# Performance work log

Hardware: AMD Instinct MI355X
Metric: run time of the kernel (lower is better)

The kernel has to match this reference:

```python
import math
import jax
import jax.numpy as jnp
from jax import lax

D_MODEL = 1024
BATCH = 2
SEQ = 16384
DEPTH = 2

GRID_W = 64
CTX_LEN = 256
HEAD_DIM = 64
N_BRANCH = 4
BRANCH_W = D_MODEL // N_BRANCH
BLOCK = 128
WINDOW = 128
ROPE_THETA = 10000.0
EPS = 1e-6
D_FF = 2816
N_SUB = 3
POOL_WINDOWS = (2, 4, 8, 16)
POOL_GROUP = BRANCH_W // len(POOL_WINDOWS)
WIN_HEADS = BRANCH_W // HEAD_DIM
WIN_KV_HEADS = WIN_HEADS // 2
GLB_HEADS = BRANCH_W // HEAD_DIM
GLB_KV_HEADS = GLB_HEADS // 2
SSM_GROUP = 16
SSM_GROUPS = BRANCH_W // SSM_GROUP
SSM_STATE = 64

O_KB = 0
O_VB = O_KB + WIN_KV_HEADS * HEAD_DIM
O_UC = O_VB + WIN_KV_HEADS * HEAD_DIM
O_KD = O_UC + BRANCH_W
O_VD = O_KD + GLB_KV_HEADS * HEAD_DIM
CTX_COLS = O_VD + GLB_KV_HEADS * HEAD_DIM
O_QB = CTX_COLS
O_QD = O_QB + WIN_HEADS * HEAD_DIM
O_XA = O_QD + GLB_HEADS * HEAD_DIM
O_GATE = O_XA + BRANCH_W
IN_W = O_GATE + N_BRANCH * D_MODEL


def rms_norm(x, g):
    x32 = x.astype(jnp.float32)
    y = x32 * lax.rsqrt(jnp.mean(x32 * x32, axis=-1, keepdims=True) + EPS)
    return (y * g.astype(jnp.float32)).astype(x.dtype)


def modulate(h, shift, scale):
    return h * (1.0 + scale) + shift


def swiglu(h, w_in, w_out):
    gate, up = jnp.split(h @ w_in, 2, axis=-1)
    return (jax.nn.silu(gate) * up) @ w_out


def split_heads(z, n_heads):
    return z.reshape(z.shape[:-1] + (n_heads, HEAD_DIM))


def rope_tables(rows):
    n_freq = HEAD_DIM // 4
    row = jnp.repeat(jnp.arange(rows), GRID_W)
    col = jnp.tile(jnp.arange(GRID_W), rows)
    inv = ROPE_THETA ** (-jnp.arange(n_freq, dtype=jnp.float32) / n_freq)
    ang = jnp.stack([row, col], axis=-1).astype(jnp.float32)[..., None] * inv
    return jnp.cos(ang), jnp.sin(ang)


def apply_rope(x, cos, sin):
    xs = x.astype(jnp.float32).reshape(x.shape[:-1] + (2, 2, HEAD_DIM // 4))
    x1, x2 = xs[..., 0, :], xs[..., 1, :]
    c = cos[None, :, None]
    s = sin[None, :, None]
    out = jnp.stack([x1 * c - x2 * s, x2 * c + x1 * s], axis=-2)
    return out.reshape(x.shape).astype(x.dtype)


def multi_scale_pool(xa, w_pool, pool_scale):
    b, n, _ = xa.shape
    xg = xa.astype(jnp.float32).reshape(b, n, len(POOL_WINDOWS), POOL_GROUP)
    csum = jnp.concatenate([jnp.zeros((b, 1, len(POOL_WINDOWS), POOL_GROUP), jnp.float32),
                            jnp.cumsum(xg, axis=1)], axis=1)
    t = jnp.arange(n)
    pooled = []
    for gi, w in enumerate(POOL_WINDOWS):
        lo = jnp.clip(t - w // 2, 0, n)
        hi = jnp.clip(t - w // 2 + w, 0, n)
        cg = csum[:, :, gi]
        pooled.append((cg[:, hi] - cg[:, lo]) / (hi - lo).astype(jnp.float32)[:, None])
    diff = jnp.stack(pooled, axis=2) - xg
    y = jnp.einsum('bngc,gcd->bngd', diff, w_pool.astype(jnp.float32))
    return (y.reshape(b, n, BRANCH_W) * pool_scale.astype(jnp.float32)).astype(xa.dtype)


def window_attention(q, k, v, kc, vc, sink):
    b, n, h, dh = q.shape
    kvh = k.shape[2]
    g = h // kvh
    nb = n // BLOCK
    n_ctx = kc.shape[1]
    qb = q.reshape(b, nb, BLOCK, kvh, g, dh)
    pad = ((0, 0), (BLOCK, BLOCK), (0, 0), (0, 0))

    def band(z):
        zp = jnp.pad(z, pad).reshape(b, nb + 2, BLOCK, kvh, dh)
        return jnp.concatenate([zp[:, :-2], zp[:, 1:-1], zp[:, 2:]], axis=2)

    kw, vw = band(k), band(v)
    scale = dh ** -0.5
    s_lat = jnp.einsum('bnqhgd,bnkhd->bnhgqk', qb, kw, preferred_element_type=jnp.float32) * scale
    rel = (jnp.arange(3 * BLOCK)[None, :] - BLOCK) - jnp.arange(BLOCK)[:, None]
    kpos = jnp.arange(nb)[:, None] * BLOCK - BLOCK + jnp.arange(3 * BLOCK)[None, :]
    mask = (jnp.abs(rel) <= WINDOW)[None] & ((kpos >= 0) & (kpos < n))[:, None, :]
    s_lat = jnp.where(mask[None, :, None, None], s_lat, -jnp.inf)
    s_ctx = jnp.einsum('bnqhgd,bchd->bnhgqc', qb, kc, preferred_element_type=jnp.float32) * scale
    sink_col = jnp.broadcast_to(sink.astype(jnp.float32).reshape(1, 1, kvh, g, 1, 1), s_lat.shape[:-1] + (1,))
    p = jax.nn.softmax(jnp.concatenate([s_lat, s_ctx, sink_col], axis=-1), axis=-1)
    p_lat = p[..., :3 * BLOCK].astype(v.dtype)
    p_ctx = p[..., 3 * BLOCK:3 * BLOCK + n_ctx].astype(v.dtype)
    o = (jnp.einsum('bnhgqk,bnkhd->bnqhgd', p_lat, vw)
         + jnp.einsum('bnhgqc,bchd->bnqhgd', p_ctx, vc))
    return o.reshape(b, n, h * dh)


def context_attention(q, k, v, sink):
    b, c, h, dh = q.shape
    kvh = k.shape[2]
    g = h // kvh
    s = jnp.einsum('bqhgd,bkhd->bhgqk', q.reshape(b, c, kvh, g, dh), k,
                   preferred_element_type=jnp.float32) * dh ** -0.5
    if sink is not None:
        sink_col = jnp.broadcast_to(sink.astype(jnp.float32).reshape(1, kvh, g, 1, 1), s.shape[:-1] + (1,))
        s = jnp.concatenate([s, sink_col], axis=-1)
    p = jax.nn.softmax(s, axis=-1)[..., :k.shape[1]]
    o = jnp.einsum('bhgqk,bkhd->bqhgd', p.astype(v.dtype), v)
    return o.reshape(b, c, h * dh)


def global_attention(q, k_all, v_all):
    b, n, h, dh = q.shape
    kvh = k_all.shape[2]
    g = h // kvh
    nb = n // BLOCK
    qb = jnp.moveaxis(q.reshape(b, nb, BLOCK, kvh, g, dh), 1, 0)
    scale = dh ** -0.5

    def one_block(qblk):
        s = jnp.einsum('bqhgd,bkhd->bhgqk', qblk, k_all, preferred_element_type=jnp.float32) * scale
        p = jax.nn.softmax(s, axis=-1)
        return jnp.einsum('bhgqk,bkhd->bqhgd', p.astype(v_all.dtype), v_all)

    o = lax.map(one_block, qb)
    return jnp.moveaxis(o, 0, 1).reshape(b, n, h * dh)


def s5_discretize(a_re, a_im, log_dt, b_re, b_im):
    lam = lax.complex(a_re.astype(jnp.float32), a_im.astype(jnp.float32))
    dt = jnp.exp(log_dt.astype(jnp.float32))[:, None]
    lam_bar = jnp.exp(lam * dt)
    b_mat = lax.complex(b_re.astype(jnp.float32), b_im.astype(jnp.float32))
    return lam_bar, ((lam_bar - 1.0) / lam)[..., None] * b_mat


def _ssm_combine(e_i, e_j):
    a_i, b_i = e_i
    a_j, b_j = e_j
    return a_j * a_i, a_j * b_i + b_j


def s5_scan(u, lam_bar, b_bar, h0):
    bu = jnp.einsum('btgh,gph->btgp', u.astype(jnp.complex64), b_bar)
    bu = bu.at[:, 0].add(lam_bar * h0)
    a = jnp.broadcast_to(lam_bar, bu.shape)
    _, states = lax.associative_scan(_ssm_combine, (a, bu), axis=1)
    return states


def s5_readout(states, c_re, c_im):
    return (jnp.einsum('btgp,ghp->btgh', states.real, c_re.astype(jnp.float32))
            - jnp.einsum('btgp,ghp->btgh', states.imag, c_im.astype(jnp.float32)))


def s5_output(y, u, d_skip, w_glu):
    b, n = y.shape[:2]
    y = (y + d_skip.astype(jnp.float32).reshape(SSM_GROUPS, SSM_GROUP) * u).reshape(b, n, BRANCH_W)
    z = jax.nn.gelu(y) @ w_glu.astype(jnp.float32)
    return z[..., :BRANCH_W] * jax.nn.sigmoid(z[..., BRANCH_W:])


def maybe_flip(z, rev):
    return jnp.flip(z, axis=1) if rev else z


def s5_branch(u_lat, u_ctx, a_re, a_im, log_dt, b_re, b_im, c_re, c_im, d_skip, w_glu, with_ctx_out):
    b, n, _ = u_lat.shape
    ul = u_lat.astype(jnp.float32).reshape(b, n, SSM_GROUPS, SSM_GROUP)
    uc = u_ctx.astype(jnp.float32).reshape(b, u_ctx.shape[1], SSM_GROUPS, SSM_GROUP)
    h_zero = jnp.zeros((b, SSM_GROUPS, SSM_STATE), jnp.complex64)
    ys_lat, ys_ctx = [], []
    for d in range(2):
        rev = d == 1
        lam_bar, b_bar = s5_discretize(a_re[d], a_im[d], log_dt[d], b_re[d], b_im[d])
        st_ctx = s5_scan(maybe_flip(uc, rev), lam_bar, b_bar, h_zero)
        st_lat = s5_scan(maybe_flip(ul, rev), lam_bar, b_bar, st_ctx[:, -1])
        ys_lat.append(maybe_flip(s5_readout(st_lat, c_re[d], c_im[d]), rev))
        if with_ctx_out:
            ys_ctx.append(maybe_flip(s5_readout(st_ctx, c_re[d], c_im[d]), rev))
    y_lat = s5_output(ys_lat[0] + ys_lat[1], ul, d_skip, w_glu).astype(u_lat.dtype)
    if not with_ctx_out:
        return y_lat, None
    y_ctx = s5_output(ys_ctx[0] + ys_ctx[1], uc, d_skip, w_glu).astype(u_ctx.dtype)
    return y_lat, y_ctx


def merge_branches(branches, gate_logits, w_branch, w_out):
    g = jax.nn.sigmoid(gate_logits.reshape(gate_logits.shape[:-1] + (N_BRANCH, D_MODEL)))
    terms = [g[..., k, :] * (y_k @ w_branch[k]) for k, y_k in enumerate(branches)]
    return sum(terms[1:], terms[0]) @ w_out


def token_mixer(h, hc, cos, sin, w_in, sink, qk_g, pool_w, pool_scale, a_re, a_im, log_dt,
                b_re, b_im, c_re, c_im, d_skip, w_glu, w_branch, w_out, with_ctx_out):
    p = h @ w_in
    pc = hc @ (w_in if with_ctx_out else w_in[:, :CTX_COLS])
    q_g, k_g = qk_g[0], qk_g[1]
    k_win_c = split_heads(pc[..., O_KB:O_VB], WIN_KV_HEADS)
    v_win_c = split_heads(pc[..., O_VB:O_UC], WIN_KV_HEADS)
    k_glb_c = rms_norm(split_heads(pc[..., O_KD:O_VD], GLB_KV_HEADS), k_g)
    v_glb_c = split_heads(pc[..., O_VD:CTX_COLS], GLB_KV_HEADS)
    y_a = multi_scale_pool(p[..., O_XA:O_GATE], pool_w, pool_scale)
    q_win = apply_rope(split_heads(p[..., O_QB:O_QD], WIN_HEADS), cos, sin)
    k_win = apply_rope(split_heads(p[..., O_KB:O_VB], WIN_KV_HEADS), cos, sin)
    v_win = split_heads(p[..., O_VB:O_UC], WIN_KV_HEADS)
    y_b = window_attention(q_win, k_win, v_win, k_win_c, v_win_c, sink)
    y_c, y_c_ctx = s5_branch(p[..., O_UC:O_KD], pc[..., O_UC:O_KD], a_re, a_im, log_dt,
                             b_re, b_im, c_re, c_im, d_skip, w_glu, with_ctx_out)
    q_glb = apply_rope(rms_norm(split_heads(p[..., O_QD:O_XA], GLB_HEADS), q_g), cos, sin)
    k_glb = apply_rope(rms_norm(split_heads(p[..., O_KD:O_VD], GLB_KV_HEADS), k_g), cos, sin)
    v_glb = split_heads(p[..., O_VD:CTX_COLS], GLB_KV_HEADS)
    y_d = global_attention(q_glb, jnp.concatenate([k_glb_c, k_glb], axis=1),
                           jnp.concatenate([v_glb_c, v_glb], axis=1))
    y = merge_branches((y_a, y_b, y_c, y_d), p[..., O_GATE:], w_branch, w_out)
    if not with_ctx_out:
# ... rest of the reference not shown
```

## Files before the change

kernel.hip:

```cpp
#include <hip/hip_cooperative_groups.h>
#include <hip/hip_runtime.h>
#include <cstdio>
#include <cstdint>
namespace pg8 {
#define PG8_LAS __attribute__((address_space(3)))
typedef unsigned short bf16_t;
typedef short bf16x8 __attribute__((ext_vector_type(8)));
typedef float f32x4 __attribute__((ext_vector_type(4)));
typedef unsigned u32x4 __attribute__((ext_vector_type(4)));
constexpr int BM = 256, BK = 64, HALF = 128, HTB = HALF * BK * 2  , STAGE_BYTES = 8 * HTB, NXCD = 8, WGM = 8;

__host__ __device__ __forceinline__ int lds_byte(int r, int c) { const int st = (r >> 4) * 2 + (c >> 5), rr = r & 15, cc = c & 31, ob = rr * 64 + cc * 2; return st * 1024 + (ob ^ (((ob >> 9) & 1) << 5)); }
__host__ __device__ __forceinline__ void stage_rc(int b, int& R, int& C) { const int st = b / 1024, sb = b % 1024, swz = sb ^ (((sb >> 9) & 1) << 5); R = (st >> 1) * 16 + swz / 64; C = (st & 1) * 32 + (swz % 64) / 2; }
__host__ __device__ __forceinline__ int perm32(int rho) { const int n = rho >> 4, i = rho & 15; return 8 * (i >> 2) + 4 * n + (i & 3); }

struct Unit { int pm, pn; };
struct Gemm { const bf16_t* A; const bf16_t* Bt; int M, N, K; };

struct StaticOrder {
    int nM, nN, nwg, G, c;
    __host__ __device__ void init(int M, int N, int G_, int c_) { nM = M / BM; nN = N / BM; nwg = nM * nN; G = G_; c = c_; }
    __host__ __device__ bool next(int i, Unit& u) const {
        const long L = (long)i * G + c; if (L >= nwg) return false;
        int wgid = (int)L; { const int q = nwg / NXCD, r = nwg % NXCD, xcd = wgid % NXCD, off = wgid / NXCD; wgid = (xcd < r ? xcd * (q + 1) : r * (q + 1) + (xcd - r) * q) + off; }
        const int nig = WGM * nN, gid = wgid / nig, fm = gid * WGM, gsz = (nM - fm) < WGM ? (nM - fm) : WGM;
        u.pm = fm + ((wgid % nig) % gsz); u.pn = (wgid % nig) / gsz; return true;
    }
    __device__ __forceinline__ void a_ready(const Unit&) const {}
    __device__ __forceinline__ void done(const Unit&) const {}
};

typedef float f32x2cv __attribute__((ext_vector_type(2))); typedef __bf16 bf16x2cv __attribute__((ext_vector_type(2)));
__device__ __forceinline__ unsigned cvt_pk_bf16(float lo, float hi) { f32x2cv v = {lo, hi}; bf16x2cv b = __builtin_convertvector(v, bf16x2cv); return __builtin_bit_cast(unsigned, b); }
typedef float f32x2 __attribute__((ext_vector_type(2)));
template <class Epi, class Sched, bool ALIGN_EPI = false, bool SP2 = false>
__device__ __forceinline__ void gemm_phase(PG8_LAS unsigned char* lds, const Gemm g, const Sched& S, const Epi& E, int tid) {
    float zf = 0.f; asm volatile("" : "+v"(zf));
    const int wid = __builtin_amdgcn_readfirstlane(tid >> 6), lane = tid & 63, wr = wid >> 2, wc = wid & 3, fr = lane & 15, fq = lane >> 4;
    const int K = g.K, nt = K / BK;
    unsigned voffA[2], voffB[2];
#pragma unroll
    for (int i = 0; i < 2; ++i) { int R, C; stage_rc(tid * 16 + i * 8192, R, C); const int Rb = Epi::PERM ? ((R & ~31) + perm32(R & 31)) : R;
        voffA[i] = (unsigned)(R * K + C) * 2u; voffB[i] = (unsigned)(Rb * K + C) * 2u; }
    const size_t kstep = (size_t)(BK * 2);
    const size_t hstep = (size_t)HALF * K * 2;
    const size_t tstep = 2 * hstep;
    const unsigned ldsw = (unsigned)wid * 1024u;
    const int aoff = lds_byte(wr * 64 + fr, fq * 8), boff = lds_byte(wc * 32 + fr, fq * 8);
#define PG8_SA(b, h) (((b) * 2 + (h)) * HTB)
#define PG8_SB(b, h) ((4 + (b) * 2 + (h)) * HTB)
#define PG8_STAGE(bufoff, gbase, voff) do { _Pragma("unroll") for (int _i = 0; _i < 2; ++_i) \
        __builtin_amdgcn_global_load_lds((const unsigned*)((const char*)(gbase) + (voff)[_i]), (PG8_LAS unsigned*)(lds + (bufoff) + ldsw + _i * 8192), 16, 0, 0); } while (0)
#define PG8_LDA(dst, b, h) do { _Pragma("unroll") for (int m = 0; m < 4; ++m) _Pragma("unroll") for (int k = 0; k < 2; ++k) dst[m][k] = *(const PG8_LAS bf16x8*)(lds + PG8_SA(b, h) + aoff + m * 2048 + k * 1024); } while (0)
#define PG8_LDB(dst, b, h) do { _Pragma("unroll") for (int n = 0; n < 2; ++n) _Pragma("unroll") for (int k = 0; k < 2; ++k) dst[n][k] = *(const PG8_LAS bf16x8*)(lds + PG8_SB(b, h) + boff + n * 2048 + k * 1024); } while (0)
#define PG8_MMA(ai, bj, At, Bt) do { __builtin_amdgcn_s_setprio(1); _Pragma("unroll") for (int m = 0; m < 4; ++m) _Pragma("unroll") for (int n = 0; n < 2; ++n) _Pragma("unroll") for (int k = 0; k < 2; ++k) \
        acc[ai][bj][m][n] = __builtin_amdgcn_mfma_f32_16x16x32_bf16(Bt[n][k], At[m][k], acc[ai][bj][m][n], 0, 0, 0); __builtin_amdgcn_s_setprio(0); } while (0)
#define PG8_WAIT_V(n) asm volatile("s_waitcnt vmcnt(" #n ")" ::: "memory")
#define PG8_WAIT_L(n) asm volatile("s_waitcnt lgkmcnt(" #n ")" ::: "memory")
#define PG8_BAR __builtin_amdgcn_s_barrier()
#define PG8_SCHED __builtin_amdgcn_sched_barrier(0)
    Unit cur, nxt; int ui = 0;
    if (!S.next(0, cur)) return;
    f32x4 acc[2][2][4][2];
#pragma unroll
    for (int a = 0; a < 2; ++a)
#pragma unroll
        for (int b = 0; b < 2; ++b)
#pragma unroll
            for (int m = 0; m < 4; ++m)
#pragma unroll
                for (int n = 0; n < 2; ++n) acc[a][b][m][n] = (f32x4){zf, zf, zf, zf};
    bf16x8 At[4][2], B0[2][2], B1[2][2];
    const char* cA = (const char*)g.A + (size_t)cur.pm * tstep; const char* cB = (const char*)g.Bt + (size_t)cur.pn * tstep;
    S.a_ready(cur);
    if constexpr (SP2) {
        PG8_STAGE(PG8_SB(0, 0), cB, voffB); PG8_STAGE(PG8_SB(0, 1), cB + hstep, voffB); PG8_STAGE(PG8_SA(0, 0), cA, voffA); PG8_STAGE(PG8_SA(0, 1), cA + hstep, voffA);
        if (wr == 1) PG8_BAR;
        PG8_WAIT_V(2); PG8_BAR;
        PG8_STAGE(PG8_SB(1, 0), cB + kstep, voffB); PG8_STAGE(PG8_SA(1, 0), cA + kstep, voffA); PG8_STAGE(PG8_SB(1, 1), cB + hstep + kstep, voffB);
        PG8_WAIT_V(6); PG8_BAR;
    } else {
        PG8_STAGE(PG8_SB(0, 0), cB, voffB); PG8_STAGE(PG8_SA(0, 0), cA, voffA); PG8_STAGE(PG8_SB(0, 1), cB + hstep, voffB); PG8_STAGE(PG8_SA(0, 1), cA + hstep, voffA);
        if (wr == 1) PG8_BAR;
        PG8_WAIT_V(4); PG8_BAR;
        PG8_STAGE(PG8_SB(1, 0), cB + kstep, voffB); PG8_STAGE(PG8_SA(1, 0), cA + kstep, voffA); PG8_STAGE(PG8_SB(1, 1), cB + hstep + kstep, voffB);
        PG8_WAIT_V(6); PG8_BAR;
    }
    for (;;) {
        const bool has_next = S.next(ui + 1, nxt);
        const char* nA = has_next ? (const char*)g.A + (size_t)nxt.pm * tstep : cA; const char* nB = has_next ? (const char*)g.Bt + (size_t)nxt.pn * tstep : cB;
#pragma nounroll
        for (int t = 0; t < nt; t += 2) {
            const bool last = (t == nt - 2);
            const char* a1 = cA + (size_t)(t + 1) * kstep;
            const char* a2 = last ? nA : cA + (size_t)(t + 2) * kstep; const char* b2 = last ? nB : cB + (size_t)(t + 2) * kstep;
            const char* a3 = a2 + kstep; const char* b3 = b2 + kstep;
            if (last && has_next) S.a_ready(nxt);
            if constexpr (SP2) {
            PG8_LDB(B0, 0, 0); PG8_LDB(B1, 0, 1); PG8_SCHED; PG8_LDA(At, 0, 0); PG8_STAGE(PG8_SA(1, 1), a1 + hstep, voffA);
            PG8_WAIT_V(8); PG8_WAIT_L(0); PG8_BAR; PG8_MMA(0, 0, At, B0); PG8_MMA(0, 1, At, B1); PG8_BAR; PG8_SCHED;
            PG8_LDA(At, 0, 1); PG8_STAGE(PG8_SB(0, 0), b2, voffB); PG8_STAGE(PG8_SB(0, 1), b2 + hstep, voffB); PG8_STAGE(PG8_SA(0, 0), a2, voffA);
            PG8_WAIT_V(8); PG8_WAIT_L(0); PG8_BAR; PG8_MMA(1, 0, At, B0); PG8_MMA(1, 1, At, B1); PG8_BAR; PG8_SCHED;
            PG8_LDB(B0, 1, 0); PG8_LDB(B1, 1, 1); PG8_SCHED; PG8_LDA(At, 1, 0); PG8_STAGE(PG8_SA(0, 1), a2 + hstep, voffA);
            PG8_WAIT_V(8); PG8_WAIT_L(0); PG8_BAR; PG8_MMA(0, 0, At, B0); PG8_MMA(0, 1, At, B1); PG8_BAR; PG8_SCHED;
            PG8_LDA(At, 1, 1); PG8_STAGE(PG8_SB(1, 0), b3, voffB); PG8_STAGE(PG8_SB(1, 1), b3 + hstep, voffB); PG8_STAGE(PG8_SA(1, 0), a3, voffA);
            PG8_WAIT_V(8); PG8_WAIT_L(0); PG8_BAR; PG8_MMA(1, 0, At, B0); PG8_MMA(1, 1, At, B1); PG8_BAR; PG8_SCHED;
            } else {
            PG8_LDB(B0, 0, 0); PG8_SCHED; PG8_LDA(At, 0, 0); PG8_STAGE(PG8_SA(1, 1), a1 + hstep, voffA);
            PG8_WAIT_L(8); PG8_BAR; PG8_WAIT_L(0); PG8_MMA(0, 0, At, B0); PG8_BAR; PG8_SCHED;
            PG8_LDB(B1, 0, 1); PG8_STAGE(PG8_SB(0, 0), b2, voffB);
            PG8_BAR; PG8_WAIT_L(0); PG8_MMA(0, 1, At, B1); PG8_BAR;
            PG8_LDA(At, 0, 1); PG8_STAGE(PG8_SA(0, 0), a2, voffA);
            PG8_BAR; PG8_WAIT_L(0); PG8_MMA(1, 0, At, B0); PG8_BAR; PG8_SCHED;
// ... 425 lines not shown
};
__device__ __forceinline__ float gelu_tanh(float x) { const float y = 0.7978845608028654f * (x + 0.044715f * x * x * x); return x * sigm(2.0f * y); }
struct EpiS5Y { static constexpr bool PERM = true, AFTER_DRAIN = false; bf16_t* Gb;
    __device__ __forceinline__ void operator()(EPI_ARGS) const { EPI_PIN
        const int g = u.pm / 5, i = u.pm - 5 * g, jn = u.pn & 1;
#pragma unroll
        for (int ai = 0; ai < 2; ++ai)
#pragma unroll
            for (int m = 0; m < 4; ++m) { const int cidx = i * 256 + ai * 128 + wr * 64 + m * 16 + fr;
                if (cidx < S5CH) {
#pragma unroll
                    for (int bj = 0; bj < 2; ++bj) { const int c = jn * 256 + bj * 128 + wc * 32 + 8 * fq, jo = c >> 4, h0 = c & 15; f32x4 a = acc[ai][bj][m][0], b = acc[ai][bj][m][1];
#pragma unroll
                        for (int j = 0; j < 4; ++j) { a[j] = gelu_tanh(a[j]); b[j] = gelu_tanh(b[j]); }
                        *(u32x4*)(Gb + (size_t)(cidx * S5L + jo) * 256 + g * 16 + h0) = pack8(a, b); } } }
    }
};
struct RowOrder { pg8::StaticOrder so; bool skip;
    __device__ void init(int N, int G, int c, bool skip_) { skip = skip_; so.init(skip_ ? NBATCH * SEQ : MR, N, G, c); }
    __device__ bool next(int i, Unit& u) const { if (!so.next(i, u)) return false; if (skip) u.pm = u.pm + 1 + (u.pm >> 6); return true; }
    __device__ __forceinline__ void a_ready(const Unit&) const {}
    __device__ __forceinline__ void done(const Unit&) const {}
};
struct S5Order { int ncol, G, c;
    __device__ bool next(int i, Unit& u) const { const int L = i * G + c; if (L >= 80 * ncol) return false; const int g = L / (5 * ncol), rem = L - g * 5 * ncol; u.pm = g * 5 + rem / ncol; u.pn = g * ncol + rem % ncol; return true; }
    __device__ __forceinline__ void a_ready(const Unit&) const {}
    __device__ __forceinline__ void done(const Unit&) const {}
};
__device__ __forceinline__ float shx(float v, int o, int lane) { return __builtin_bit_cast(float, __builtin_amdgcn_ds_bpermute((lane ^ o) << 2, __builtin_bit_cast(int, v))); }
__device__ __forceinline__ float wave_sum(float v, int lane) {
#pragma unroll
    for (int o = 1; o < 64; o <<= 1) v += shx(v, o, lane);
    return v;
}
__device__ __forceinline__ void tr_item(const float* W, int K, int ldw, int src_c0, bf16* WT, int dst_r0, int k0, LAS float* scr, int lane) {
#pragma unroll 16
    for (int i = 0; i < 32; ++i) { const int kk = 2 * i + (lane >> 5); scr[kk * 33 + (lane & 31)] = W[(size_t)(k0 + kk) * ldw + src_c0 + (lane & 31)]; }
    LDS_WAIT(); asm volatile("" ::: "memory");
    const int c = lane & 7;
#pragma unroll
    for (int j = 0; j < 4; ++j) { const int n = (lane >> 3) + 8 * j; const LAS float* s = scr + (8 * c) * 33 + n;
        v4u o; o.x = pk2(s[0 * 33], s[1 * 33]); o.y = pk2(s[2 * 33], s[3 * 33]); o.z = pk2(s[4 * 33], s[5 * 33]); o.w = pk2(s[6 * 33], s[7 * 33]);
        *(v4u*)(WT + (size_t)(dst_r0 + n) * K + k0 + 8 * c) = o; }
    LDS_WAIT(); asm volatile("" ::: "memory");
}
constexpr int CONV_ITEMS = 2 * 2816 + 2 * 1408 + 2816 + 4 * 128 + 512 + 64;
__device__ __forceinline__ void conv_item(Frame& F, int l, int it, LAS float* scr) {
    int r = it; const int lane = F.lane;
// ... 59 lines not shown
    for (int it = gw; it < CONV_ITEMS; it += NGW) conv_item(F, l, it, scr);
    for (int it = NGW - 1 - gw; it < 512; it += NGW) s5_table_item(F, l, it, scr);
    const int gt = gw * 64 + F.lane, NGT = NGW * 64;
    { bf16* Wp = WSP(bf16, WS_WPT); const float* pw = AIN(12) + (size_t)l * 4 * 64 * 64; const float* ps = AIN(13) + l * 256;
      for (int e = gt; e < 65536; e += NGT) { const int n = e >> 8, k = e & 255; Wp[e] = (bf16)(((n >> 6) == (k >> 6)) ? f2bf(pw[((n >> 6) * 64 + (k & 63)) * 64 + (n & 63)] * ps[n]) : 0u); } }
    { bf16* A2 = WSP(bf16, WS_A2); unsigned z_ = 0u; asm volatile("" : "+v"(z_)); for (int e = gt; e < 16 * S5ROWS * 32; e += NGT) { const int row = e >> 5, c8 = e & 31; *(v4u*)(A2 + (size_t)row * S5K + 512 + c8 * 8) = (v4u){z_, z_, z_, z_}; } }
}
__device__ __forceinline__ void mod_phase(Frame& F) {
    LAS float* red = (LAS float*)F.lds;
    for (int it = F.vcu; it < DEPTH * (NSUBMOD / 64); it += F.G) { const int l = it / (NSUBMOD / 64), n = (it % (NSUBMOD / 64)) * 64 + F.lane;
        const float* w = AIN(4) + ((size_t)l * DM + F.wave * 128) * NSUBMOD + n; float a0 = 0.f, a1 = 0.f, a2 = 0.f;
#pragma unroll 16
        for (int k = 0; k < 128; ++k) { const int kk = F.wave * 128 + k; const float c0 = AIN(1)[kk], c1 = AIN(1)[DM + kk], c2 = AIN(3)[kk]; const float wv = w[(size_t)k * NSUBMOD];
            a0 += c0 * sigm(c0) * wv; a1 += c1 * sigm(c1) * wv; a2 += c2 * sigm(c2) * wv; }
        red[(F.wave * 3 + 0) * 64 + F.lane] = a0; red[(F.wave * 3 + 1) * 64 + F.lane] = a1; red[(F.wave * 3 + 2) * 64 + F.lane] = a2;
        __syncthreads();
        if (F.wave < 3) { float s = AIN(5)[l * NSUBMOD + n];
#pragma unroll
            for (int w8 = 0; w8 < 8; ++w8) s += red[(w8 * 3 + F.wave) * 64 + F.lane];
            WSP(float, WS_MOD)[((size_t)l * 3 + F.wave) * NSUBMOD + n] = s; }
        __syncthreads();
    }
}
__device__ __forceinline__ void norm_phase(Frame& F, int l, int sub, const float* lat, const float* ctxp) {
    const int gw = F.vcu * NWAVES + F.wave, NGW = F.G * NWAVES; const float* gptr = AIN(6) + (size_t)(l * 3 + sub) * DM; bf16* HN = WSP(bf16, WS_HN);
    for (int r0 = gw; r0 < MR; r0 += 2 * NGW) { f32x4 v[2][4]; float s[2]; const float* mod[2]; int rr[2];
#pragma unroll
        for (int q2 = 0; q2 < 2; ++q2) { int r = r0 + q2 * NGW; if (r >= MR) r = r0; rr[q2] = r; const int b = r / TOK, i = r - b * TOK;
            const float* xr = i < CTXL ? ctxp + (size_t)(b * CTXL + i) * DM : lat + (size_t)(b * SEQ + i - CTXL) * DM;
            mod[q2] = WSP(float, WS_MOD) + ((size_t)l * 3 + (i < CTXL ? 2 : b)) * NSUBMOD + sub * 3072; s[q2] = 0.f;
#pragma unroll
            for (int j = 0; j < 4; ++j) v[q2][j] = *((const f32x4*)xr + F.lane + 64 * j); }
#pragma unroll
        for (int q2 = 0; q2 < 2; ++q2) {
#pragma unroll
            for (int j = 0; j < 4; ++j) s[q2] += (v[q2][j].x * v[q2][j].x + v[q2][j].y * v[q2][j].y) + (v[q2][j].z * v[q2][j].z + v[q2][j].w * v[q2][j].w);
            const float rstd = 1.0f / sqrtf(wave_sum(s[q2], F.lane) * (1.0f / DM) + EPS);
            if (q2 == 0 || rr[1] != rr[0]) {
#pragma unroll
                for (int j = 0; j < 4; ++j) { const f32x4 gg = *((const f32x4*)gptr + F.lane + 64 * j), sh = *((const f32x4*)mod[q2] + F.lane + 64 * j), sc = *((const f32x4*)(mod[q2] + DM) + F.lane + 64 * j);
                    const f32x4 o = (v[q2][j] * rstd * gg) * (sc + 1.0f) + sh;
                    *((unsigned long long*)(HN + (size_t)rr[q2] * DM) + F.lane + 64 * j) = (unsigned long long)pk2(o.x, o.y) | ((unsigned long long)pk2(o.z, o.w) << 32); } } }
    }
}
__device__ __forceinline__ void final_norm_phase(Frame& F) {
    const int gw = F.vcu * NWAVES + F.wave, NGW = F.G * NWAVES; const float* gptr = AIN(25);
    for (int r = gw; r < NBATCH * SEQ; r += NGW) { float* xr = AOUT + (size_t)r * DM; f32x4 v[4]; float s = 0.f;
#pragma unroll
        for (int j = 0; j < 4; ++j) { v[j] = *((const f32x4*)xr + F.lane + 64 * j); s += (v[j].x * v[j].x + v[j].y * v[j].y) + (v[j].z * v[j].z + v[j].w * v[j].w); }
        const float rstd = 1.0f / sqrtf(wave_sum(s, F.lane) * (1.0f / DM) + EPS);
#pragma unroll
        for (int j = 0; j < 4; ++j) { const f32x4 gg = *((const f32x4*)gptr + F.lane + 64 * j); *((f32x4*)xr + F.lane + 64 * j) = v[j] * rstd * gg; }
    }
}
__device__ __forceinline__ void post_phase(Frame& F, int l) {
// ... 10 lines not shown
        float x[3][4];
#pragma unroll
        for (int it = 0; it < 3; ++it) { const bf16* p = it < 2 ? Q + (size_t)r * 512 + (it * 4 + hh) * 64 + d : K + (size_t)r * 256 + hh * 64 + d;
            x[it][0] = bf2f(p[0]); x[it][1] = bf2f(p[16]); x[it][2] = bf2f(p[32]); x[it][3] = bf2f(p[48]); }
        float cr = 1.f, sr = 0.f, cc = 1.f, sc = 0.f;
        if (lat) { sincosf((float)(t >> 6) * inv, &sr, &cr); sincosf((float)(t & 63) * inv, &sc, &cc); }
#pragma unroll
        for (int it = 0; it < 3; ++it) { float x0 = x[it][0], x1 = x[it][1], x2 = x[it][2], x3 = x[it][3];
            const bool nrm = (it == 1) || (it == 2 && hh >= 2);
            float ss = (x0 * x0 + x1 * x1) + (x2 * x2 + x3 * x3);
            ss += shx(ss, 1, lane); ss += shx(ss, 2, lane); ss += shx(ss, 4, lane); ss += shx(ss, 8, lane);
            if (nrm) { const float rs = 1.0f / sqrtf(ss * (1.0f / 64.0f) + EPS); const float* gp = it == 1 ? qg : kg; x0 *= rs * gp[d]; x1 *= rs * gp[d + 16]; x2 *= rs * gp[d + 32]; x3 *= rs * gp[d + 48]; }
            float o0 = x0 * cr - x1 * sr, o1 = x1 * cr + x0 * sr, o2 = x2 * cc - x3 * sc, o3 = x3 * cc + x2 * sc;
            if (it < 2) { o0 *= attn_body::C2; o1 *= attn_body::C2; o2 *= attn_body::C2; o3 *= attn_body::C2; }
            x[it][0] = o0; x[it][1] = o1; x[it][2] = o2; x[it][3] = o3; }
#pragma unroll
        for (int it = 0; it < 3; ++it) { bf16* p = it < 2 ? Q + (size_t)r * 512 + (it * 4 + hh) * 64 + d : K + (size_t)r * 256 + hh * 64 + d;
            p[0] = (bf16)f2bf(x[it][0]); p[16] = (bf16)f2bf(x[it][1]); p[32] = (bf16)f2bf(x[it][2]); p[48] = (bf16)f2bf(x[it][3]); }
#pragma unroll
        for (int j = 0; j < 4; ++j) DF[(size_t)r * 256 + j * 64 + lane] = (bf16)f2bf(pd[j]);
    }
}
__device__ __forceinline__ void s5_carry_phase(Frame& F, int l) {
    if (F.wave != 0 || F.vcu >= 64) return;
    const int b = F.vcu >> 5, d = (F.vcu >> 4) & 1, g = F.vcu & 15, p = F.lane;
    const int ix = ((l * 2 + d) * 16 + g) * 64 + p; const float are = AIN(14)[ix], aim = AIN(15)[ix], dt = expf(AIN(16)[(l * 2 + d) * 16 + g]);
    const float mg = expf(are * dt * (float)S5L); float sn, cs; sincosf(aim * dt * (float)S5L, &sn, &cs); const float Lr = mg * cs, Li = mg * sn;
    const float* E = WSP(float, WS_E) + (size_t)g * S5ROWS * 256 + d * 128 + p; bf16* A2 = WSP(bf16, WS_A2) + (size_t)g * S5ROWS * S5K + 512 + d * 128 + p;
    float sr = 0.f, si = 0.f;
#pragma unroll 1
    for (int k0 = 0; k0 < 520; k0 += 65) { float er[65], ei[65];
#pragma unroll
        for (int k = 0; k < 65; ++k) { const int kk = k0 + k; const int ch = d == 0 ? kk : (kk < 8 ? 7 - kk : 527 - kk); const size_t row = (size_t)b * 520 + ch; er[k] = E[row * 256]; ei[k] = E[row * 256 + 64]; }
#pragma unroll
        for (int k = 0; k < 65; ++k) { const int kk = k0 + k; const int ch = d == 0 ? kk : (kk < 8 ? 7 - kk : 527 - kk); const size_t row = (size_t)b * 520 + ch;
            A2[row * S5K] = (bf16)f2bf(sr); A2[row * S5K + 64] = (bf16)f2bf(si);
            const float nr = Lr * sr - Li * si + er[k], ni = Lr * si + Li * sr + ei[k]; sr = nr; si = ni; } }
}
__device__ __forceinline__ void attn_one(Frame& F, int l, int kind, int b, int h, int qb, char* lds) {
    using namespace attn_body;
    const attn_body::bf16* Q = (const attn_body::bf16*)WSP(::bf16, WS_Q); const attn_body::bf16* K = (const attn_body::bf16*)WSP(::bf16, WS_K); const attn_body::bf16* V = (const attn_body::bf16*)WSP(::bf16, WS_V);
    attn_body::bf16* O = (attn_body::bf16*)WSP(::bf16, WS_Y4) + (size_t)(kind == 0 ? 1 : 3) * MR * 256;
    const size_t row0 = (size_t)b * TOK + (size_t)qb * 256;
    const attn_body::bf16* Qu = Q + row0 * 512 + kind * 256 + h * 64; const attn_body::bf16* Kh = K + (size_t)b * TOK * 256 + kind * 128 + (h >> 1) * 64; const attn_body::bf16* Vh = V + (size_t)b * TOK * 256 + kind * 128 + (h >> 1) * 64;
    attn_body::bf16* Ou = O + row0 * 256 + h * 64;
    if (kind == 0) { int NT = 4, shift = 0;
        if (qb > 0) { const int lo = (4 * qb - 2) < 4 ? 4 : (4 * qb - 2), hi = (4 * qb + 5) > 259 ? 259 : (4 * qb + 5); NT = 4 + hi - lo + 1; shift = lo - 4; }
        attn_unit<8, true>(Qu, Kh, Vh, Ou, NT, shift, (qb - 1) * 256, AIN(10)[l * 4 + h] * LOG2E, lds, F.wave * 64 + F.lane);
// ... 76 lines not shown
    }
    __syncthreads();
}

constexpr size_t WS_BAR = 16384;
#ifndef MK_SPLIT
#define MK_SPLIT 0
#endif
constexpr int N_PHASES = 2 + DEPTH * 14 + 1;
__global__ void __launch_bounds__(NWAVES * 64, 2) mk_fwd(Args args) {
    extern __shared__ __attribute__((aligned(16))) unsigned char lds[];
    Frame F;
    F.lds = (LAS unsigned char*)lds; F.lane = 0; F.wave = __builtin_amdgcn_readfirstlane(threadIdx.x >> 6);
    F.G = gridDim.x; { const int bx = blockIdx.x; F.vcu = (F.G % 8 == 0) ? (bx % 8) * (F.G / 8) + bx / 8 : bx; }
    { volatile LAS unsigned* st_ = (volatile LAS unsigned*)(F.lds + RING_BYTES + 512); if (threadIdx.x < 2) st_[threadIdx.x] = 0u; __syncthreads();
      (void)xcd_barrier_post((unsigned*)(AWS + WS_BAR), st_); }
    const int lo = args.ph_lo, hi = args.ph_hi; int ph = 0;
#ifndef ONLY_MASK
#define ONLY_MASK 0xffffffffu
#endif
#define SEL(n) ((ONLY_MASK >> (n)) & 1u)
#define PH_BEGIN if (lo <= ph && ph < hi) { { int l_; asm volatile("v_mbcnt_lo_u32_b32 %0, -1, 0\n\tv_mbcnt_hi_u32_b32 %0, -1, %0" : "=v"(l_)); F.lane = l_; }
#define PH_END   if (ph + 1 < hi) { asm volatile("s_waitcnt vmcnt(0) lgkmcnt(0)" ::: "memory");   \
        if (ph == 0) cg::this_grid().sync();   \
        else { XcdBarrier xb_; xb_.bar = (unsigned*)(AWS + WS_BAR); xb_.x = xb_xcc_id(); xb_.st = (volatile LAS unsigned*)(F.lds + RING_BYTES + 512); xcd_barrier(xb_); } } } ++ph;
#define GEMM(EPI, SCHEDT, A_, B_, K_, S_, E_) pg8::gemm_phase<EPI, SCHEDT, true, true>(F.lds, pg8::Gemm{(const pg8::bf16_t*)(A_), (const pg8::bf16_t*)(B_), 0, 0, (K_)}, S_, E_, F.wave * 64 + F.lane)
    float* XC = WSP(float, WS_XC);
    PH_BEGIN if (SEL(1)) { prep_layer(F, 0); __syncthreads(); mod_phase(F); } PH_END
#pragma unroll 1
    for (int l = 0; l < DEPTH; ++l) {
        const bool last = (l == DEPTH - 1);
        const float* MODl = WSP(float, WS_MOD) + (size_t)l * 3 * NSUBMOD;
        const float* srcL = l == 0 ? AIN(0) : AOUT; const float* srcC = l == 0 ? AIN(2) : XC;
        PH_BEGIN if (SEL(2)) { if (l > 0) { prep_layer(F, l); } norm_phase(F, l, 0, srcL, srcC); } PH_END
#pragma unroll 1
        for (int f = 0; f < 2; ++f) {
            if (f == 1) {
                PH_BEGIN if (SEL(3)) { { RowOrder S; S.init(1536, F.G, (int)blockIdx.x, false); EpiRoute E{WSP(bf16_t, WS_Q), WSP(bf16_t, WS_K), WSP(bf16_t, WS_V), WSP(bf16_t, WS_A2), WSP(bf16_t, WS_XA)};
                    GEMM(EpiRoute, RowOrder, WSP(bf16, WS_HN), WSP(bf16, WS_WINT), DM, S, E); } } PH_END
                PH_BEGIN if (SEL(4)) { { post_phase(F, l); S5Order S{1, F.G, (int)blockIdx.x}; EpiF32 E{WSP(float, WS_E)}; GEMM(EpiF32, S5Order, WSP(bf16, WS_A2), WSP(bf16, WS_BTE), S5K, S, E); } } PH_END
                PH_BEGIN if (SEL(5)) { { s5_carry_phase(F, l); RowOrder S; S.init(256, F.G, (int)blockIdx.x, last); EpiPlain E{WSP(bf16_t, WS_Y4), 256}; GEMM(EpiPlain, RowOrder, WSP(bf16, WS_DIFF), WSP(bf16, WS_WPT), 256, S, E); } } PH_END
                PH_BEGIN if (SEL(6)) { { S5Order S{2, F.G, (int)blockIdx.x}; EpiS5Y E{WSP(bf16_t, WS_G)}; GEMM(EpiS5Y, S5Order, WSP(bf16, WS_A2), WSP(bf16, WS_BTY), S5K, S, E); } } PH_END
                PH_BEGIN if (SEL(7)) { { RowOrder S; S.init(512, F.G, (int)blockIdx.x, last); EpiGlu E{WSP(bf16_t, WS_Y4) + (size_t)2 * MR * 256}; GEMM(EpiGlu, RowOrder, WSP(bf16, WS_G), WSP(bf16, WS_WGT), 256, S, E);
                    attn_phase(F, l, (char*)lds); } } PH_END
                PH_BEGIN if (SEL(8)) { { RowOrder S; S.init(DM, F.G, (int)blockIdx.x, last);
#pragma unroll 1
                    for (int k = 0; k < 4; ++k) { EpiGate Eg{WSP(bf16_t, WS_GS)}; GEMM(EpiGate, RowOrder, WSP(bf16, WS_HN), WSP(bf16, WS_WINT) + (size_t)(1536 + k * 1024) * DM, DM, S, Eg);
                        const bf16* Ak = WSP(bf16, WS_Y4) + (size_t)k * MR * 256; const bf16* Bk = WSP(bf16, WS_WBT) + (size_t)k * DM * 256;
                        if (k == 0) { EpiMerge<true> Em{WSP(bf16_t, WS_GS), WSP(bf16_t, WS_T)}; GEMM(EpiMerge<true>, RowOrder, Ak, Bk, 256, S, Em); }
                        else { EpiMerge<false> Em{WSP(bf16_t, WS_GS), WSP(bf16_t, WS_T)}; GEMM(EpiMerge<false>, RowOrder, Ak, Bk, 256, S, Em); } } } } PH_END
                PH_BEGIN if (SEL(9)) { { RowOrder S; S.init(DM, F.G, (int)blockIdx.x, last); EpiResid E{AOUT, XC, AOUT, XC, MODl + 1 * 3072 + 2048, 1.0f}; GEMM(EpiResid, RowOrder, WSP(bf16, WS_T), WSP(bf16, WS_WOT), DM, S, E); } } PH_END
                PH_BEGIN if (SEL(10)) { norm_phase(F, l, 2, AOUT, XC); } PH_END
            }
            PH_BEGIN if (SEL(11)) { { RowOrder S; S.init(5632, F.G, (int)blockIdx.x, last && f == 1); EpiSwiglu E{WSP(bf16_t, WS_HID)}; GEMM(EpiSwiglu, RowOrder, WSP(bf16, WS_HN), WSP(bf16, WS_W1T) + (size_t)f * 5632 * DM, DM, S, E); } } PH_END
            PH_BEGIN if (SEL(12)) { { RowOrder S; S.init(DM, F.G, (int)blockIdx.x, last && f == 1); const bool first = (l == 0 && f == 0);
                EpiResid E{first ? AIN(0) : AOUT, first ? AIN(2) : XC, AOUT, XC, MODl + (f == 0 ? 0 : 2) * 3072 + 2048, 0.5f};
                GEMM(EpiResid, RowOrder, WSP(bf16, WS_HID), WSP(bf16, WS_W2T) + (size_t)f * DM * DFF, DFF, S, E); } } PH_END
            if (f == 0) { PH_BEGIN if (SEL(13)) { norm_phase(F, l, 1, AOUT, XC); } PH_END }
        }
    }
    PH_BEGIN if (SEL(14)) { final_norm_phase(F); } PH_END
}

extern "C" void kernel_launch(void* const* d_in, const int* in_sizes, int n_in, void* d_out, int out_size, void* d_ws, size_t ws_size, hipStream_t stream) {
    static int grid = 0;
    if (grid == 0) {
        int dev = 0, cus = 0, per_cu = 0;
        if (n_in != 26 || ws_size < WS_END) { fprintf(stderr, "kernel_launch: unexpected inputs (n_in %d, ws %zu < %zu)\n", n_in, ws_size, (size_t)WS_END); grid = -1; return; }
        hipGetDevice(&dev); hipDeviceGetAttribute(&cus, hipDeviceAttributeMultiprocessorCount, dev);
        hipFuncSetAttribute((const void*)mk_fwd, hipFuncAttributeMaxDynamicSharedMemorySize, LDS_BYTES);
        hipOccupancyMaxActiveBlocksPerMultiprocessor(&per_cu, (const void*)mk_fwd, NWAVES * 64, LDS_BYTES);
        if (per_cu < 1) { fprintf(stderr, "kernel_launch: occupancy query says %d blocks per CU\n", per_cu); per_cu = 1; }
        (void)hipGetLastError();
        grid = cus * per_cu;
    }
    if (grid < 0) return;
    Args a{};
    for (int i = 0; i < 26; ++i) a.in[i] = (const float*)d_in[i];
    a.out = (float*)d_out; a.ws = (unsigned char*)d_ws;
#if MK_SPLIT
    for (int p = 0; p < N_PHASES; ++p) { a.ph_lo = p; a.ph_hi = p + 1; hipLaunchKernelGGL(mk_fwd, dim3(grid), dim3(NWAVES * 64), LDS_BYTES, stream, a); }
// ... 9 lines not shown
```

Before: 6.149 ms.

## Split-K context-row GEMM tiles into fp32 partials reduced in following norm phase

The context-token row tiles of the output-projection and FFN down-projection GEMMs are removed from the row-ordered schedule and recomputed as split-K slices, each writing fp32 partial sums to workspace. The residual add for context rows is then done inside the next norm phase, which sums the partials, applies the gate and updates XC. The aim is to shorten the tail of the long-K context tiles so the late tiles no longer leave most CUs idle. It also moves the S5 carry work to the last 64 blocks and swaps the phase-0 grid sync for the XCD barrier. The cost is extra fp32 partial traffic and a reduction loop in the norm phase, and correctness depends on the WS_Y4 workspace being free at those points.

```diff
diff --git a/kernel.hip b/kernel.hip
--- a/kernel.hip
+++ b/kernel.hip
@@ -14,8 +14,8 @@
 __host__ __device__ __forceinline__ void stage_rc(int b, int& R, int& C) { const int st = b / 1024, sb = b % 1024, swz = sb ^ (((sb >> 9) & 1) << 5); R = (st >> 1) * 16 + swz / 64; C = (st & 1) * 32 + (swz % 64) / 2; }
 __host__ __device__ __forceinline__ int perm32(int rho) { const int n = rho >> 4, i = rho & 15; return 8 * (i >> 2) + 4 * n + (i & 3); }
 
-struct Unit { int pm, pn; };
-struct Gemm { const bf16_t* A; const bf16_t* Bt; int M, N, K; };
+struct Unit { int pm, pn, k0; };
+struct Gemm { const bf16_t* A; const bf16_t* Bt; int M, N, K, ld; };
 
 struct StaticOrder {
     int nM, nN, nwg, G, c;
@@ -24,7 +24,7 @@
         const long L = (long)i * G + c; if (L >= nwg) return false;
         int wgid = (int)L; { const int q = nwg / NXCD, r = nwg % NXCD, xcd = wgid % NXCD, off = wgid / NXCD; wgid = (xcd < r ? xcd * (q + 1) : r * (q + 1) + (xcd - r) * q) + off; }
         const int nig = WGM * nN, gid = wgid / nig, fm = gid * WGM, gsz = (nM - fm) < WGM ? (nM - fm) : WGM;
-        u.pm = fm + ((wgid % nig) % gsz); u.pn = (wgid % nig) / gsz; return true;
+        u.pm = fm + ((wgid % nig) % gsz); u.pn = (wgid % nig) / gsz; u.k0 = 0; return true;
     }
     __device__ __forceinline__ void a_ready(const Unit&) const {}
     __device__ __forceinline__ void done(const Unit&) const {}
@@ -41,9 +41,9 @@
     unsigned voffA[2], voffB[2];
 #pragma unroll
     for (int i = 0; i < 2; ++i) { int R, C; stage_rc(tid * 16 + i * 8192, R, C); const int Rb = Epi::PERM ? ((R & ~31) + perm32(R & 31)) : R;
-        voffA[i] = (unsigned)(R * K + C) * 2u; voffB[i] = (unsigned)(Rb * K + C) * 2u; }
+        voffA[i] = (unsigned)(R * g.ld + C) * 2u; voffB[i] = (unsigned)(Rb * g.ld + C) * 2u; }
     const size_t kstep = (size_t)(BK * 2);
-    const size_t hstep = (size_t)HALF * K * 2;
+    const size_t hstep = (size_t)HALF * g.ld * 2;
     const size_t tstep = 2 * hstep;
     const unsigned ldsw = (unsigned)wid * 1024u;
     const int aoff = lds_byte(wr * 64 + fr, fq * 8), boff = lds_byte(wc * 32 + fr, fq * 8);
@@ -71,7 +71,7 @@
 #pragma unroll
                 for (int n = 0; n < 2; ++n) acc[a][b][m][n] = (f32x4){zf, zf, zf, zf};
     bf16x8 At[4][2], B0[2][2], B1[2][2];
-    const char* cA = (const char*)g.A + (size_t)cur.pm * tstep; const char* cB = (const char*)g.Bt + (size_t)cur.pn * tstep;
+    const char* cA = (const char*)g.A + (size_t)cur.pm * tstep + (size_t)cur.k0 * 2; const char* cB = (const char*)g.Bt + (size_t)cur.pn * tstep + (size_t)cur.k0 * 2;
     S.a_ready(cur);
     if constexpr (SP2) {
         PG8_STAGE(PG8_SB(0, 0), cB, voffB); PG8_STAGE(PG8_SB(0, 1), cB + hstep, voffB); PG8_STAGE(PG8_SA(0, 0), cA, voffA); PG8_STAGE(PG8_SA(0, 1), cA + hstep, voffA);
@@ -88,7 +88,7 @@
     }
     for (;;) {
         const bool has_next = S.next(ui + 1, nxt);
-        const char* nA = has_next ? (const char*)g.A + (size_t)nxt.pm * tstep : cA; const char* nB = has_next ? (const char*)g.Bt + (size_t)nxt.pn * tstep : cB;
+        const char* nA = has_next ? (const char*)g.A + (size_t)nxt.pm * tstep + (size_t)nxt.k0 * 2 : cA; const char* nB = has_next ? (const char*)g.Bt + (size_t)nxt.pn * tstep + (size_t)nxt.k0 * 2 : cB;
 #pragma nounroll
         for (int t = 0; t < nt; t += 2) {
             const bool last = (t == nt - 2);
@@ -560,8 +560,26 @@
     __device__ __forceinline__ void a_ready(const Unit&) const {}
     __device__ __forceinline__ void done(const Unit&) const {}
 };
+struct CtxSliceOrder { int nsl, G, c;
+    __device__ bool next(int i, Unit& u) const { const int L = i * G + c; if (L >= 8 * nsl) return false; const int t = L / nsl, sl = L - t * nsl; u.pm = (t >> 2) ? 65 : 0; u.pn = t & 3; u.k0 = sl * 256; return true; }
+    __device__ __forceinline__ void a_ready(const Unit&) const {}
+    __device__ __forceinline__ void done(const Unit&) const {}
+};
+struct EpiPart { static constexpr bool PERM = true, AFTER_DRAIN = false; float* P;
+    __device__ __forceinline__ void operator()(EPI_ARGS) const { EPI_PIN
+        const int sl = u.k0 >> 8, bb = u.pm ? 1 : 0; float* base = P + ((size_t)(sl * 2 + bb) * 256 + wr * 64 + fr) * DM + u.pn * 256 + wc * 32 + 8 * fq;
+#pragma unroll
+        for (int ai = 0; ai < 2; ++ai)
+#pragma unroll
+            for (int m = 0; m < 4; ++m)
+#pragma unroll
+                for (int bj = 0; bj < 2; ++bj)
+#pragma unroll
+                    for (int n = 0; n < 2; ++n) *(f32x4*)(base + (size_t)(ai * 128 + m * 16) * DM + bj * 128 + 4 * n) = acc[ai][bj][m][n];
+    }
+};
 struct S5Order { int ncol, G, c;
-    __device__ bool next(int i, Unit& u) const { const int L = i * G + c; if (L >= 80 * ncol) return false; const int g = L / (5 * ncol), rem = L - g * 5 * ncol; u.pm = g * 5 + rem / ncol; u.pn = g * ncol + rem % ncol; return true; }
+    __device__ bool next(int i, Unit& u) const { const int L = i * G + c; if (L >= 80 * ncol) return false; const int g = L / (5 * ncol), rem = L - g * 5 * ncol; u.pm = g * 5 + rem / ncol; u.pn = g * ncol + rem % ncol; u.k0 = 0; return true; }
     __device__ __forceinline__ void a_ready(const Unit&) const {}
     __device__ __forceinline__ void done(const Unit&) const {}
 };
@@ -667,15 +685,22 @@
         __syncthreads();
     }
 }
-__device__ __forceinline__ void norm_phase(Frame& F, int l, int sub, const float* lat, const float* ctxp) {
+__device__ __forceinline__ void norm_phase(Frame& F, int l, int sub, const float* lat, const float* ctxp, const float* part = nullptr, int nsl = 0, const float* pgate = nullptr, float psc = 0.f, const float* psrc = nullptr, float* pdst = nullptr) {
     const int gw = F.vcu * NWAVES + F.wave, NGW = F.G * NWAVES; const float* gptr = AIN(6) + (size_t)(l * 3 + sub) * DM; bf16* HN = WSP(bf16, WS_HN);
     for (int r0 = gw; r0 < MR; r0 += 2 * NGW) { f32x4 v[2][4]; float s[2]; const float* mod[2]; int rr[2];
 #pragma unroll
         for (int q2 = 0; q2 < 2; ++q2) { int r = r0 + q2 * NGW; if (r >= MR) r = r0; rr[q2] = r; const int b = r / TOK, i = r - b * TOK;
             const float* xr = i < CTXL ? ctxp + (size_t)(b * CTXL + i) * DM : lat + (size_t)(b * SEQ + i - CTXL) * DM;
             mod[q2] = WSP(float, WS_MOD) + ((size_t)l * 3 + (i < CTXL ? 2 : b)) * NSUBMOD + sub * 3072; s[q2] = 0.f;
-#pragma unroll
-            for (int j = 0; j < 4; ++j) v[q2][j] = *((const f32x4*)xr + F.lane + 64 * j); }
+            if (part != nullptr && i < CTXL) { const size_t ro = (size_t)(b * CTXL + i) * DM;
+#pragma unroll
+                for (int j = 0; j < 4; ++j) { f32x4 a = {0.f, 0.f, 0.f, 0.f};
+                    for (int sl = 0; sl < nsl; ++sl) a += *((const f32x4*)(part + (size_t)sl * 2 * CTXL * DM + ro) + F.lane + 64 * j);
+                    const f32x4 o = *((const f32x4*)(psrc + ro) + F.lane + 64 * j) + (*((const f32x4*)pgate + F.lane + 64 * j) * psc) * a;
+                    if (q2 == 0 || r != r0) *((f32x4*)(pdst + ro) + F.lane + 64 * j) = o; v[q2][j] = o; } }
+            else {
+#pragma unroll
+                for (int j = 0; j < 4; ++j) v[q2][j] = *((const f32x4*)xr + F.lane + 64 * j); } }
 #pragma unroll
         for (int q2 = 0; q2 < 2; ++q2) {
 #pragma unroll
@@ -732,8 +757,9 @@
     }
 }
 __device__ __forceinline__ void s5_carry_phase(Frame& F, int l) {
-    if (F.wave != 0 || F.vcu >= 64) return;
-    const int b = F.vcu >> 5, d = (F.vcu >> 4) & 1, g = F.vcu & 15, p = F.lane;
+    const int cid = (int)blockIdx.x - (F.G - 64);
+    if (F.wave != 0 || cid < 0) return;
+    const int b = cid >> 5, d = (cid >> 4) & 1, g = cid & 15, p = F.lane;
     const int ix = ((l * 2 + d) * 16 + g) * 64 + p; const float are = AIN(14)[ix], aim = AIN(15)[ix], dt = expf(AIN(16)[(l * 2 + d) * 16 + g]);
     const float mg = expf(are * dt * (float)S5L); float sn, cs; sincosf(aim * dt * (float)S5L, &sn, &cs); const float Lr = mg * cs, Li = mg * sn;
     const float* E = WSP(float, WS_E) + (size_t)g * S5ROWS * 256 + d * 128 + p; bf16* A2 = WSP(bf16, WS_A2) + (size_t)g * S5ROWS * S5K + 512 + d * 128 + p;
@@ -856,9 +882,10 @@
 #define SEL(n) ((ONLY_MASK >> (n)) & 1u)
 #define PH_BEGIN if (lo <= ph && ph < hi) { { int l_; asm volatile("v_mbcnt_lo_u32_b32 %0, -1, 0\n\tv_mbcnt_hi_u32_b32 %0, -1, %0" : "=v"(l_)); F.lane = l_; }
 #define PH_END   if (ph + 1 < hi) { asm volatile("s_waitcnt vmcnt(0) lgkmcnt(0)" ::: "memory");   \
-        if (ph == 0) cg::this_grid().sync();   \
+        if (hi < 0) cg::this_grid().sync();   \
         else { XcdBarrier xb_; xb_.bar = (unsigned*)(AWS + WS_BAR); xb_.x = xb_xcc_id(); xb_.st = (volatile LAS unsigned*)(F.lds + RING_BYTES + 512); xcd_barrier(xb_); } } } ++ph;
-#define GEMM(EPI, SCHEDT, A_, B_, K_, S_, E_) pg8::gemm_phase<EPI, SCHEDT, true, true>(F.lds, pg8::Gemm{(const pg8::bf16_t*)(A_), (const pg8::bf16_t*)(B_), 0, 0, (K_)}, S_, E_, F.wave * 64 + F.lane)
+#define GEMM(EPI, SCHEDT, A_, B_, K_, S_, E_) pg8::gemm_phase<EPI, SCHEDT, true, true>(F.lds, pg8::Gemm{(const pg8::bf16_t*)(A_), (const pg8::bf16_t*)(B_), 0, 0, (K_), (K_)}, S_, E_, F.wave * 64 + F.lane)
+#define GEMML(EPI, SCHEDT, A_, B_, K_, LD_, S_, E_) pg8::gemm_phase<EPI, SCHEDT, true, true>(F.lds, pg8::Gemm{(const pg8::bf16_t*)(A_), (const pg8::bf16_t*)(B_), 0, 0, (K_), (LD_)}, S_, E_, F.wave * 64 + F.lane)
     float* XC = WSP(float, WS_XC);
     PH_BEGIN if (SEL(1)) { prep_layer(F, 0); __syncthreads(); mod_phase(F); } PH_END
 #pragma unroll 1
@@ -866,7 +893,7 @@
         const bool last = (l == DEPTH - 1);
         const float* MODl = WSP(float, WS_MOD) + (size_t)l * 3 * NSUBMOD;
         const float* srcL = l == 0 ? AIN(0) : AOUT; const float* srcC = l == 0 ? AIN(2) : XC;
-        PH_BEGIN if (SEL(2)) { if (l > 0) { prep_layer(F, l); } norm_phase(F, l, 0, srcL, srcC); } PH_END
+        PH_BEGIN if (SEL(2)) { if (l > 0) { prep_layer(F, l); } if (l > 0) norm_phase(F, l, 0, srcL, srcC, WSP(float, WS_Y4), 11, WSP(float, WS_MOD) + (size_t)(l - 1) * 3 * NSUBMOD + 2 * 3072 + 2048 + 2 * NSUBMOD, 0.5f, XC, XC); else norm_phase(F, l, 0, srcL, srcC); } PH_END
 #pragma unroll 1
         for (int f = 0; f < 2; ++f) {
             if (f == 1) {
@@ -883,14 +910,16 @@
                         const bf16* Ak = WSP(bf16, WS_Y4) + (size_t)k * MR * 256; const bf16* Bk = WSP(bf16, WS_WBT) + (size_t)k * DM * 256;
                         if (k == 0) { EpiMerge<true> Em{WSP(bf16_t, WS_GS), WSP(bf16_t, WS_T)}; GEMM(EpiMerge<true>, RowOrder, Ak, Bk, 256, S, Em); }
                         else { EpiMerge<false> Em{WSP(bf16_t, WS_GS), WSP(bf16_t, WS_T)}; GEMM(EpiMerge<false>, RowOrder, Ak, Bk, 256, S, Em); } } } } PH_END
-                PH_BEGIN if (SEL(9)) { { RowOrder S; S.init(DM, F.G, (int)blockIdx.x, last); EpiResid E{AOUT, XC, AOUT, XC, MODl + 1 * 3072 + 2048, 1.0f}; GEMM(EpiResid, RowOrder, WSP(bf16, WS_T), WSP(bf16, WS_WOT), DM, S, E); } } PH_END
-                PH_BEGIN if (SEL(10)) { norm_phase(F, l, 2, AOUT, XC); } PH_END
+                PH_BEGIN if (SEL(9)) { { RowOrder S; S.init(DM, F.G, (int)blockIdx.x, true); EpiResid E{AOUT, XC, AOUT, XC, MODl + 1 * 3072 + 2048, 1.0f}; GEMM(EpiResid, RowOrder, WSP(bf16, WS_T), WSP(bf16, WS_WOT), DM, S, E); }
+                    if (!last) { CtxSliceOrder S{4, F.G, (int)blockIdx.x}; EpiPart E{WSP(float, WS_Y4)}; GEMML(EpiPart, CtxSliceOrder, WSP(bf16, WS_T), WSP(bf16, WS_WOT), 256, DM, S, E); } } PH_END
+                PH_BEGIN if (SEL(10)) { if (!last) norm_phase(F, l, 2, AOUT, XC, WSP(float, WS_Y4), 4, MODl + 1 * 3072 + 2048 + 2 * NSUBMOD, 1.0f, XC, XC); else norm_phase(F, l, 2, AOUT, XC); } PH_END
             }
             PH_BEGIN if (SEL(11)) { { RowOrder S; S.init(5632, F.G, (int)blockIdx.x, last && f == 1); EpiSwiglu E{WSP(bf16_t, WS_HID)}; GEMM(EpiSwiglu, RowOrder, WSP(bf16, WS_HN), WSP(bf16, WS_W1T) + (size_t)f * 5632 * DM, DM, S, E); } } PH_END
-            PH_BEGIN if (SEL(12)) { { RowOrder S; S.init(DM, F.G, (int)blockIdx.x, last && f == 1); const bool first = (l == 0 && f == 0);
+            PH_BEGIN if (SEL(12)) { { RowOrder S; S.init(DM, F.G, (int)blockIdx.x, true); const bool first = (l == 0 && f == 0);
                 EpiResid E{first ? AIN(0) : AOUT, first ? AIN(2) : XC, AOUT, XC, MODl + (f == 0 ? 0 : 2) * 3072 + 2048, 0.5f};
-                GEMM(EpiResid, RowOrder, WSP(bf16, WS_HID), WSP(bf16, WS_W2T) + (size_t)f * DM * DFF, DFF, S, E); } } PH_END
-            if (f == 0) { PH_BEGIN if (SEL(13)) { norm_phase(F, l, 1, AOUT, XC); } PH_END }
+                GEMM(EpiResid, RowOrder, WSP(bf16, WS_HID), WSP(bf16, WS_W2T) + (size_t)f * DM * DFF, DFF, S, E); }
+                if (!(last && f == 1)) { CtxSliceOrder S{11, F.G, (int)blockIdx.x}; EpiPart E{WSP(float, WS_Y4)}; GEMML(EpiPart, CtxSliceOrder, WSP(bf16, WS_HID), WSP(bf16, WS_W2T) + (size_t)f * DM * DFF, 256, DFF, S, E); } } PH_END
+            if (f == 0) { PH_BEGIN if (SEL(13)) { norm_phase(F, l, 1, AOUT, XC, WSP(float, WS_Y4), 11, MODl + 0 * 3072 + 2048 + 2 * NSUBMOD, 0.5f, l == 0 ? AIN(2) : XC, XC); } PH_END }
         }
     }
     PH_BEGIN if (SEL(14)) { final_norm_phase(F); } PH_END
```

Result: faster. 5.985 ms (-2.7%).
